# Performance work log

Measured on AMD Instinct MI355X. Metric: run time of the kernel, lower is better.

The kernel has to match this reference:

```python
import math
import jax, jax.numpy as jnp
from jax import lax
import numpy as np

D_MODEL = 1024
BATCH = 2
SEQ = 16384
DEPTH = 4

DN_ALPHA = (2.0 * DEPTH) ** 0.25
DN_BETA = (8.0 * DEPTH) ** -0.25
LN_EPS = 1e-5
RMS_EPS = 1e-6
ROPE_THETA = 10000.0
QBLK = 128
ADA_SCALE = 0.2
MLA_HEADS = 8
MLA_NOPE = 64
MLA_ROPE = 32
MLA_V = 64
MLA_Q_RANK = 3 * D_MODEL // 8
MLA_KV_RANK = D_MODEL // 4
SWA_HEADS = 8
SWA_KV_HEADS = 2
SWA_HD = 64
SWA_WINDOW = 128
RET_HEADS = 4
RET_DK = 128
RET_DV = 128
RET_CHUNK = 128
S5_WIDTH = D_MODEL // 2
S5_GROUP = 16
S5_GROUPS = S5_WIDTH // S5_GROUP
S5_STATE = 64
D_FF = 4 * D_MODEL
N_EVEN = (DEPTH + 1) // 2
N_ODD = DEPTH // 2
ATT_IN = MLA_Q_RANK + MLA_KV_RANK + MLA_ROPE + SWA_HEADS * SWA_HD + 2 * SWA_KV_HEADS * SWA_HD
ATT_OUT = MLA_HEADS * MLA_V + SWA_HEADS * SWA_HD
REC_IN = RET_HEADS * (2 * RET_DK + 2 * RET_DV) + S5_WIDTH
REC_OUT = RET_HEADS * RET_DV + S5_WIDTH


def layer_norm(x, g, b):
    xf = x.astype(jnp.float32)
    mu = jnp.mean(xf, axis=-1, keepdims=True)
    var = jnp.mean(jnp.square(xf - mu), axis=-1, keepdims=True)
    return ((xf - mu) * lax.rsqrt(var + LN_EPS)).astype(x.dtype) * g + b


def rms_norm(x, g):
    xf = x.astype(jnp.float32)
    return (xf * lax.rsqrt(jnp.mean(xf * xf, axis=-1, keepdims=True) + RMS_EPS)).astype(x.dtype) * g


def rope_tables(seq, dim):
    inv = ROPE_THETA ** (-jnp.arange(0, dim, 2, dtype=jnp.float32) / dim)
    ang = jnp.arange(seq, dtype=jnp.float32)[:, None] * inv[None, :]
    return jnp.cos(ang), jnp.sin(ang)


def apply_rope(x, cos, sin):
    x1, x2 = jnp.split(x, 2, axis=-1)
    out = jnp.concatenate([x1 * cos - x2 * sin, x2 * cos + x1 * sin], axis=-1)
    return out.astype(x.dtype)


def adaln(cond, w, b):
    mod = (cond @ w + b)[:, None, :]
    return jnp.split(mod, 3, axis=-1)


def mla_attention(c_q, c_kv, k_rope_in, q_norm, w_uq, kv_norm, w_ukv, cos, sin):
    B, S, _ = c_q.shape
    H = MLA_HEADS
    q = (rms_norm(c_q, q_norm) @ w_uq).reshape(B, S, H, MLA_NOPE + MLA_ROPE)
    q_nope = q[..., :MLA_NOPE]
    q_rope = apply_rope(q[..., MLA_NOPE:], cos[:, None], sin[:, None])
    kv = (rms_norm(c_kv, kv_norm) @ w_ukv).reshape(B, S, H, MLA_NOPE + MLA_V)
    k_nope, v = kv[..., :MLA_NOPE], kv[..., MLA_NOPE:]
    k_rope = apply_rope(k_rope_in, cos, sin)
    scale = (MLA_NOPE + MLA_ROPE) ** -0.5
    nq = S // QBLK
    qn_blk = q_nope.reshape(B, nq, QBLK, H, MLA_NOPE).transpose(1, 0, 2, 3, 4)
    qr_blk = q_rope.reshape(B, nq, QBLK, H, MLA_ROPE).transpose(1, 0, 2, 3, 4)
    kpos = jnp.arange(S)

    def block(args):
        qn, qr, i = args
        s = jnp.einsum('bqhd,bkhd->bhqk', qn, k_nope) + jnp.einsum('bqhr,bkr->bhqk', qr, k_rope)
        s = s.astype(jnp.float32) * scale
        qpos = i * QBLK + jnp.arange(QBLK)
        s = jnp.where(kpos[None, :] <= qpos[:, None], s, -jnp.inf)
        p = jax.nn.softmax(s, axis=-1).astype(v.dtype)
        return jnp.einsum('bhqk,bkhe->bqhe', p, v)

    o = lax.map(block, (qn_blk, qr_blk, jnp.arange(nq)))
    return o.transpose(1, 0, 2, 3, 4).reshape(B, S, H * MLA_V)


def swa_attention(q, k, v, sinks, cos, sin):
    B, S, _ = q.shape
    KV, HD, W = SWA_KV_HEADS, SWA_HD, SWA_WINDOW
    G = SWA_HEADS // KV
    q = apply_rope(q.reshape(B, S, KV, G, HD), cos[:, None, None], sin[:, None, None])
    k = apply_rope(k.reshape(B, S, KV, HD), cos[:, None], sin[:, None])
    v = v.reshape(B, S, KV, HD)
    nb = S // W
    qb = q.reshape(B, nb, W, KV, G, HD)
    kb = k.reshape(B, nb, W, KV, HD)
    vb = v.reshape(B, nb, W, KV, HD)
    shift = lambda t: jnp.concatenate([jnp.zeros_like(t[:, :1]), t[:, :-1]], axis=1)
    kc = jnp.concatenate([shift(kb), kb], axis=2)
    vc = jnp.concatenate([shift(vb), vb], axis=2)
    s = jnp.einsum('bnqhgd,bnshd->bnhgqs', qb, kc).astype(jnp.float32) * HD ** -0.5
    i = jnp.arange(W)[:, None]
    j = jnp.arange(2 * W)[None, :]
    band = (j > i) & (j <= i + W)
    blk = jnp.arange(nb)[:, None, None]
    valid = band[None] & ((blk > 0) | (j[None] >= W))
    s = jnp.where(valid[None, :, None, None], s, -jnp.inf)
    sink = sinks.astype(jnp.float32).reshape(KV, G)[None, None, :, :, None, None]
    m = jnp.maximum(jnp.max(s, axis=-1, keepdims=True), sink)
    p = jnp.exp(s - m)
    p = (p / (jnp.sum(p, axis=-1, keepdims=True) + jnp.exp(sink - m))).astype(v.dtype)
    o = jnp.einsum('bnhgqs,bnshd->bnqhgd', p, vc)
    return o.reshape(B, S, SWA_HEADS * HD)


def retention(q, k, v, g, cos, sin):
    B, S, _ = q.shape
    H, DK, DV, C = RET_HEADS, RET_DK, RET_DV, RET_CHUNK
    q = apply_rope(q.reshape(B, S, H, DK), cos[:, None], sin[:, None]).astype(jnp.float32)
    k = apply_rope(k.reshape(B, S, H, DK), cos[:, None], sin[:, None]).astype(jnp.float32) * DK ** -0.5
    v = v.reshape(B, S, H, DV).astype(jnp.float32)
    nc = S // C
    log_gamma = jnp.log(1.0 - 2.0 ** (-5.0 - jnp.arange(H, dtype=jnp.float32)))
    idx = jnp.arange(C, dtype=jnp.float32)
    diff = idx[:, None] - idx[None, :]
    decay = jnp.where(diff >= 0, jnp.exp(log_gamma[:, None, None] * jnp.maximum(diff, 0.0)), 0.0)
    qc = q.reshape(B, nc, C, H, DK)
    kc = k.reshape(B, nc, C, H, DK)
    vc = v.reshape(B, nc, C, H, DV)
    sc = jnp.einsum('bnihd,bnjhd->bnhij', qc, kc) * decay[None, None]
    intra = jnp.einsum('bnhij,bnjhe->bnihe', sc, vc)
    to_end = jnp.exp(log_gamma[:, None] * (C - 1.0 - idx)[None, :])
    kd = kc * to_end.T[None, None, :, :, None]
    U = jnp.einsum('bnjhd,bnjhe->nbhde', kd, vc)
    chunk_decay = jnp.exp(log_gamma * C)[None, :, None, None]

    def step(state, u):
        return chunk_decay * state + u, state

    _, s_prev = lax.scan(step, jnp.zeros((B, H, DK, DV), jnp.float32), U)
    from_start = jnp.exp((idx + 1.0)[:, None] * log_gamma[None, :])
    cross = jnp.einsum('bnihd,nbhde->bnihe', qc, s_prev) * from_start[None, None, :, :, None]
    o = (intra + cross).reshape(B, S, H, DV)
    mu = jnp.mean(o, axis=-1, keepdims=True)
    var = jnp.mean(jnp.square(o - mu), axis=-1, keepdims=True)
    o = ((o - mu) * lax.rsqrt(var + LN_EPS)).reshape(B, S, H * DV)
    return (jax.nn.silu(g.astype(jnp.float32)) * o).astype(g.dtype)


def s5_layer(u, a_re, a_im, log_step, b_re, b_im, c_re, c_im, d, glu_w, glu_b):
    B, S, W = u.shape
    G, P, N = S5_GROUPS, S5_GROUP, S5_STATE
    uf = u.astype(jnp.float32).reshape(B, S, G, P)
    dt = jnp.exp(log_step.astype(jnp.float32))[:, None]
    lr, li = a_re.astype(jnp.float32), a_im.astype(jnp.float32)
    mag = jnp.exp(lr * dt)
    ar, ai = mag * jnp.cos(li * dt), mag * jnp.sin(li * dt)
    den = lr * lr + li * li
    cr = ((ar - 1.0) * lr + ai * li) / den
    ci = (ai * lr - (ar - 1.0) * li) / den
    br, bi = b_re.astype(jnp.float32), b_im.astype(jnp.float32)
    bbar_r = cr[..., None] * br - ci[..., None] * bi
    bbar_i = cr[..., None] * bi + ci[..., None] * br
    bu_r = jnp.einsum('bsgp,gnp->bsgn', uf, bbar_r)
    bu_i = jnp.einsum('bsgp,gnp->bsgn', uf, bbar_i)
    a_r = jnp.broadcast_to(ar, (1, S, G, N))
    a_i = jnp.broadcast_to(ai, (1, S, G, N))

    def combine(e1, e2):
        a1r, a1i, b1r, b1i = e1
        a2r, a2i, b2r, b2i = e2
        return (a2r * a1r - a2i * a1i, a2r * a1i + a2i * a1r,
                a2r * b1r - a2i * b1i + b2r, a2r * b1i + a2i * b1r + b2i)

    _, _, xr, xi = lax.associative_scan(combine, (a_r, a_i, bu_r, bu_i), axis=1)
    y = (jnp.einsum('bsgn,gpn->bsgp', xr, c_re.astype(jnp.float32))
         - jnp.einsum('bsgn,gpn->bsgp', xi, c_im.astype(jnp.float32)))
    y = (y.reshape(B, S, W) + d * uf.reshape(B, S, W)).astype(u.dtype)
    y = jax.nn.gelu(y)
    return y * jax.nn.sigmoid(y @ glu_w + glu_b)


def attention_mixer(h, w_in, q_norm, w_uq, kv_norm, w_ukv, sinks, w_out, rope_mla, rope_swa):
    z = h @ w_in
    sizes = [MLA_Q_RANK, MLA_KV_RANK, MLA_ROPE, SWA_HEADS * SWA_HD, SWA_KV_HEADS * SWA_HD]
    c_q, c_kv, k_rope, sq, sk, sv = jnp.split(z, np.cumsum(sizes).tolist(), axis=-1)
    o_a = mla_attention(c_q, c_kv, k_rope, q_norm, w_uq, kv_norm, w_ukv, *rope_mla)
    o_b = swa_attention(sq, sk, sv, sinks, *rope_swa)
    return jnp.concatenate([o_a, o_b], axis=-1) @ w_out


def recurrent_mixer(h, w_in, a_re, a_im, log_step, b_re, b_im, c_re, c_im, d, glu_w, glu_b, w_out, rope_ret):
    z = h @ w_in
    sizes = [RET_HEADS * RET_DK, RET_HEADS * RET_DK, RET_HEADS * RET_DV, RET_HEADS * RET_DV]
    rq, rk, rv, rg, u = jnp.split(z, np.cumsum(sizes).tolist(), axis=-1)
    o_c = retention(rq, rk, rv, rg, *rope_ret)
    o_d = s5_layer(u, a_re, a_im, log_step, b_re, b_im, c_re, c_im, d, glu_w, glu_b)
    return jnp.concatenate([o_c, o_d], axis=-1) @ w_out


def setup_inputs(seed: int = 0) -> dict:
    key = jax.random.key(seed)
    ks = iter(jax.random.split(key, 32))
    f32 = jnp.float32
    nrm = lambda shape, scale: jax.random.normal(next(ks), shape, f32) * scale
    G, P, N = S5_GROUPS, S5_GROUP, S5_STATE
    return {
        'x': nrm((BATCH, SEQ, D_MODEL), 1.0),
        'c': nrm((BATCH, D_MODEL), 1.0),
        'ada_w': nrm((DEPTH, 2, D_MODEL, 3 * D_MODEL), ADA_SCALE * D_MODEL ** -0.5),
        'ada_b': nrm((DEPTH, 2, 3 * D_MODEL), 0.01),
        'ln_g': 1.0 + nrm((DEPTH, 2, D_MODEL), 0.02),
        'ln_b': nrm((DEPTH, 2, D_MODEL), 0.02),
        'att_w_in': nrm((N_EVEN, D_MODEL, ATT_IN), D_MODEL ** -0.5),
        'mla_q_norm': 1.0 + nrm((N_EVEN, MLA_Q_RANK), 0.02),
        'mla_w_uq': nrm((N_EVEN, MLA_Q_RANK, MLA_HEADS * (MLA_NOPE + MLA_ROPE)), MLA_Q_RANK ** -0.5),
        'mla_kv_norm': 1.0 + nrm((N_EVEN, MLA_KV_RANK), 0.02),
        'mla_w_ukv': nrm((N_EVEN, MLA_KV_RANK, MLA_HEADS * (MLA_NOPE + MLA_V)), MLA_KV_RANK ** -0.5),
        'swa_sinks': nrm((N_EVEN, SWA_HEADS), 0.5),
        'att_w_out': nrm((N_EVEN, ATT_OUT, D_MODEL), DN_BETA * ATT_OUT ** -0.5),
        'rec_w_in': nrm((N_ODD, D_MODEL, REC_IN), D_MODEL ** -0.5),
        's5_a_re': -0.5 + nrm((N_ODD, G, N), 0.01),
        's5_a_im': jnp.pi * jnp.arange(N, dtype=f32)[None, None, :] + nrm((N_ODD, G, N), 0.01),
        's5_log_step': jax.random.uniform(next(ks), (N_ODD, G), f32, math.log(1e-3), math.log(1e-1)),
        's5_b_re': nrm((N_ODD, G, N, P), (2.0 * P) ** -0.5),
# ... rest of the reference not shown
```

## Files before the change

### kernel.hip

```cpp
#include <hip/hip_runtime.h>
#include <hip/hip_cooperative_groups.h>
#include <cstdio>
namespace cg = cooperative_groups;

typedef unsigned short u16;
using bf16x8 = __attribute__((ext_vector_type(8))) short;
using f32x16 = __attribute__((ext_vector_type(16))) float;
using u32x4 = __attribute__((ext_vector_type(4))) unsigned;
typedef __attribute__((address_space(3))) unsigned lds_u32;
using f32x4 = __attribute__((ext_vector_type(4))) float;
#define DI __device__ __forceinline__
#define MFMA(a, b, c) __builtin_amdgcn_mfma_f32_32x32x16_bf16((a), (b), (c), 0, 0, 0)

constexpr int T_ = 32768, S_ = 16384;
constexpr float LOG2E = 1.4426950408889634f;
constexpr float DN_ALPHA = 1.6817928305074290f;
constexpr float MLA_QSCALE = 0.10206207261596575f * LOG2E;
constexpr float SWA_QSCALE = 0.125f * LOG2E;
constexpr float RET_KSCALE = 0.08838834764831845f;
constexpr int LDH = 1088, LDHID = 4160, LDW1 = 1088, LDW2 = 4160, LDV = S_ + 64, LDKB = 832, LDZR = 2112, LDYT = 576, LDGLU = 576;

constexpr size_t OFF_MOD = 0;
constexpr size_t OFF_CTR = OFF_MOD + 8 * 2 * 3072 * 4;
constexpr size_t OFF_BAR = OFF_CTR + 256;
// ... 703 lines not shown
    if (kt + 2 < ntile) MGLOAD(0, kt + 2);
    __builtin_amdgcn_sched_barrier(0);
    compute(kt, 0); compute(kt, 1);
    MSWRITE(1, 1);
    __syncthreads();
    if (kt + 3 < ntile) MGLOAD(1, kt + 3);
    __builtin_amdgcn_sched_barrier(0);
    compute(kt + 1, 0); compute(kt + 1, 1);
    if (kt + 2 < ntile) MSWRITE(0, 0);
    __syncthreads();
  }
#undef MGLOAD
#undef MSWRITE
  l += __shfl_xor(l, 32);
  const float inv = 1.f / l;
#pragma unroll
  for (int mt = 0; mt < 2; ++mt)
#pragma unroll
    for (int qd = 0; qd < 4; ++qd) {
      const int e0 = mt * 32 + 8 * qd + 4 * hf;
      uint2 ov;
      ov.x = pack2(ot[mt][4 * qd + 0] * inv, ot[mt][4 * qd + 1] * inv);
      ov.y = pack2(ot[mt][4 * qd + 2] * inv, ot[mt][4 * qd + 3] * inv);
      *(uint2*)(o + tq * LDH + h * 64 + e0) = ov;
    }
}

DI void swa_item(const Params& p, int j, int b, int nblk, int kvh, char* smem) {
  const int tid = opqv(threadIdx.x) & 255, lane = tid & 63, w = tid >> 6, l32 = lane & 31, hf = lane >> 5;
  char* ws = opq(p.ws);
  const u16* SQ = (const u16*)(ws + OFF_SQ); const u16* SK = (const u16*)(ws + OFF_SK); const u16* SV = (const u16*)(ws + OFF_SV);
  u16* o = (u16*)(ws + OFF_OE);
  char* sk = smem; char* sv = smem + 256 * 144;
  const int ws0 = 128 * (nblk - 1);
#pragma unroll
  for (int i = 0; i < 8; ++i) {
    const int c = tid + 256 * i, row = c >> 3, ch = c & 7, pos = ws0 + row;
    uint4 kv = make_uint4(0, 0, 0, 0), vv = make_uint4(0, 0, 0, 0);
    if (pos >= 0) {
      kv = *(const uint4*)(SK + ((size_t)b * S_ + pos) * 128 + kvh * 64 + ch * 8);
      vv = *(const uint4*)(SV + ((size_t)b * S_ + pos) * 128 + kvh * 64 + ch * 8);
    }
    *(uint4*)(sk + row * 144 + ch * 16) = kv;
    char* vb = sv + (ch * 8) * 528 + row * 2;
    *(u16*)(vb + 0 * 528) = (u16)(vv.x & 0xffffu); *(u16*)(vb + 1 * 528) = (u16)(vv.x >> 16);
    *(u16*)(vb + 2 * 528) = (u16)(vv.y & 0xffffu); *(u16*)(vb + 3 * 528) = (u16)(vv.y >> 16);
    *(u16*)(vb + 4 * 528) = (u16)(vv.z & 0xffffu); *(u16*)(vb + 5 * 528) = (u16)(vv.z >> 16);
    *(u16*)(vb + 6 * 528) = (u16)(vv.w & 0xffffu); *(u16*)(vb + 7 * 528) = (u16)(vv.w >> 16);
  }
  __syncthreads();
  const size_t tq = (size_t)b * S_ + nblk * 128 + w * 32 + l32;
  const int qloc = 128 + w * 32 + l32;
#pragma unroll 1
  for (int g = 0; g < 4; ++g) {
    const int head = kvh * 4 + g;
    bf16x8 qf[4];
#pragma unroll
    for (int s = 0; s < 4; ++s) qf[s] = *(const bf16x8*)(SQ + tq * 512 + head * 64 + s * 16 + hf * 8);
    f32x16 st[5];
    const float sink2 = p.swa_sinks[j * 8 + head] * LOG2E;
    float mx = sink2;
#pragma unroll
    for (int tt = 0; tt < 5; ++tt) {
      const int kb = w * 32 + tt * 32;
      st[tt] = zero16();
#pragma unroll
      for (int s = 0; s < 4; ++s) {
        const bf16x8 kf = *(const bf16x8*)(sk + (kb + l32) * 144 + (s * 16 + hf * 8) * 2);
        st[tt] = MFMA(kf, qf[s], st[tt]);
      }
#pragma unroll
      for (int r = 0; r < 16; ++r) {
        const int kloc = kb + crow(r, hf);
        const bool valid = (kloc <= qloc) && (kloc > qloc - 128) && (ws0 + kloc >= 0);
        const float v = valid ? st[tt][r] : -1e30f;
        st[tt][r] = v; mx = fmaxf(mx, v);
      }
    }
    mx = fmaxf(mx, __shfl_xor(mx, 32));
    float ps = 0.f;
#pragma unroll
    for (int tt = 0; tt < 5; ++tt)
#pragma unroll
      for (int r = 0; r < 16; ++r) { const float pv = ex2(st[tt][r] - mx); st[tt][r] = pv; ps += pv; }
    ps += __shfl_xor(ps, 32);
    const float inv = 1.f / (ps + ex2(sink2 - mx));
    f32x16 ot[2]; ot[0] = zero16(); ot[1] = zero16();
#pragma unroll
    for (int tt = 0; tt < 5; ++tt) {
      const int kb = w * 32 + tt * 32;
#pragma unroll
      for (int s = 0; s < 2; ++s) {
        const bf16x8 pf = pack8(st[tt], s);
#pragma unroll
        for (int mt = 0; mt < 2; ++mt) {
          const char* vp = sv + (mt * 32 + l32) * 528 + (kb + s * 16 + hf * 4) * 2;
          const bf16x8 vf = join8(*(const uint2*)vp, *(const uint2*)(vp + 16));
          ot[mt] = MFMA(vf, pf, ot[mt]);
        }
      }
    }
#pragma unroll
    for (int mt = 0; mt < 2; ++mt)
#pragma unroll
      for (int qd = 0; qd < 4; ++qd) {
        const int e0 = mt * 32 + 8 * qd + 4 * hf;
        uint2 ov;
        ov.x = pack2(ot[mt][4 * qd + 0] * inv, ot[mt][4 * qd + 1] * inv);
        ov.y = pack2(ot[mt][4 * qd + 2] * inv, ot[mt][4 * qd + 3] * inv);
        *(uint2*)(o + tq * LDH + 512 + head * 64 + e0) = ov;
      }
  }
  __syncthreads();
}

DI void attn_phase(const Params& p, int j, int ctr_idx, char* smem) {
  __shared__ int s_item;
  const int xcd = blockIdx.x & 7;
  int* ctr = (int*)(p.ws + OFF_CTR) + 16 + ctr_idx * 8 + xcd;
  const int nmla = 128, nswa = 32;
  const int half = opqv(threadIdx.x) >> 8;
  char* sm = smem + half * HALF_SMEM;
  for (;;) {
    __syncthreads();
    if (threadIdx.x == 0) s_item = atomicAdd(ctr, 1);
    __syncthreads();
    const int it = s_item;
    if (it >= nmla + nswa) break;
    if (it < nmla) {
      const int qb = 63 - (it >> 1), bh = xcd * 2 + (it & 1);
      mla_item(p, qb, bh >> 3, bh & 7, smem);
    } else {
      const int k = (xcd * nswa + (it - nmla)) * 2 + half;
      swa_item(p, j, k >> 8, (k >> 1) & 127, k & 1, sm);
    }
  }
}

DI void rec_in_phase(const Params& p, int j, char* smem) {
  const int tid = opqv(threadIdx.x), lane = tid & 63, w = tid >> 6, wm = w >> 2, wn = w & 3, l32 = lane & 31, hf = lane >> 5;
  char* ws = opq(p.ws);
  const u16* A = (const u16*)(ws + OFF_HY);
  const u16* Wt = (const u16*)(ws + OFF_W_RECIN) + (size_t)j * 2560 * LDW1;
  u16* zr = (u16*)(ws + OFF_ZR); u16* ug = (u16*)(ws + OFF_UG);
  const float2* rt128 = (const float2*)(ws + OFF_RT128);
  const int nN = 10;
  for (int lt = blockIdx.x >> 3; lt < 16 * nN; lt += gridDim.x >> 3) {
    int mt, nt; tile_map(lt, 16, nN, 16, 2, mt, nt);
    const int m0 = mt * 256, n0 = nt * 256;
    gemm_tile(A + (size_t)m0 * LDH, LDH, 16, nullptr, 0, 0, Wt + (size_t)n0 * LDW1, LDW1, smem, [&](f32x16(&acc)[2][2], int moff) {
      const int m0_ = m0 + moff;
      int l32_ = l32, hf_ = hf; asm volatile("" : "+v"(l32_), "+v"(hf_));
      const int C64 = n0 + wn * 64;
#pragma unroll
      for (int i = 0; i < 2; ++i) {
        const int rb = m0_ + wm * 64 + i * 32;
        if (C64 < 1024) {
          const int fi = ((C64 & 127) >> 1) + l32_, cbase = C64 & ~127;
          const float sc = (C64 >= 512) ? RET_KSCALE : 1.f;
#pragma unroll
          for (int r = 0; r < 16; ++r) {
            const int t = rb + crow(r, hf_), pos = t & (S_ - 1);
            const float2 cs = rt128[pos * 64 + fi];
            const float x1 = acc[i][0][r], x2 = acc[i][1][r];
            zr[(size_t)t * LDZR + cbase + fi] = f2bf((x1 * cs.x - x2 * cs.y) * sc);
            zr[(size_t)t * LDZR + cbase + 64 + fi] = f2bf((x2 * cs.x + x1 * cs.y) * sc);
          }
        } else if (C64 < 2048) {
#pragma unroll
          for (int jn = 0; jn < 2; ++jn)
#pragma unroll
            for (int r = 0; r < 16; ++r) zr[(size_t)(rb + crow(r, hf_)) * LDZR + C64 + jn * 32 + l32_] = f2bf(acc[i][jn][r]);
        } else {
#pragma unroll
          for (int jn = 0; jn < 2; ++jn) {
            const int cl = C64 - 2048 + jn * 32 + l32_, g = cl >> 4, pp = cl & 15;
#pragma unroll
            for (int r = 0; r < 16; ++r) ug[((size_t)g * T_ + rb + crow(r, hf_)) * 16 + pp] = f2bf(acc[i][jn][r]);
          }
        }
      }
    });
  }
}

DI void s5_fill(const Params& p, int j) {
  const int tid = opqv(threadIdx.x), nb = gridDim.x, bid = blockIdx.x;
  char* ws = opq(p.ws);
  const float4* s5z = (const float4*)(ws + OFF_S5Z) + j * 2048; const float2* bbar = (const float2*)(ws + OFF_BBAR) + j * 2048 * 16;
  const float* ktab = (const float*)(ws + OFF_KTAB) + (size_t)j * 32 * 32 * 256;
  u16* WE = (u16*)(ws + OFF_WE); u16* WY = (u16*)(ws + OFF_WY);
  for (int idx = bid * NTHR + tid; idx < 32 * 256 * 512; idx += nb * NTHR) {
    const int g = idx >> 17, n2 = (idx >> 9) & 255, k = idx & 511, jj = k >> 4, q = k & 15, n = n2 & 63;
    if (n2 >= 128) { WE[idx] = 0; continue; }
    const float4 z = s5z[g * 64 + n];
    const float d = (float)(31 - jj);
    const float mg = expf(d * z.x), ang = d * z.y; float sn_, cs_; sincos_(ang, sn_, cs_);
    const float er = mg * cs_, ei = mg * sn_;
    const float2 bb = bbar[(g * 64 + n) * 16 + q];
    const float v = (n2 < 64) ? (er * bb.x - ei * bb.y) : (er * bb.y + ei * bb.x);
    WE[idx] = f2bf(v);
  }
  for (int idx = bid * NTHR + tid; idx < 32 * 512 * 640; idx += nb * NTHR) {
    const int g = idx / (512 * 640), rem = idx - g * (512 * 640), mrow = rem / 640, k = rem - mrow * 640;
    const int i = mrow >> 4, pp = mrow & 15;
    float v;
    if (k < 512) {
      const int jj = k >> 4, q = k & 15, d = i - jj;
      v = (d >= 0) ? ktab[(g * 32 + d) * 256 + pp * 16 + q] : 0.f;
      if (d == 0 && q == pp) v += p.s5_d[j * 512 + g * 16 + pp];
    } else {
      const int n2 = k - 512, n = n2 & 63;
      const float4 z = s5z[g * 64 + n];
      const float d = (float)(i + 1);
      const float mg = expf(d * z.x), ang = d * z.y; float sn_, cs_; sincos_(ang, sn_, cs_);
    const float er = mg * cs_, ei = mg * sn_;
      const float cr = p.s5_c_re[((j * 32 + g) * 16 + pp) * 64 + n], ci = p.s5_c_im[((j * 32 + g) * 16 + pp) * 64 + n];
      v = (n2 < 64) ? (cr * er - ci * ei) : -(cr * ei + ci * er);
    }
    WY[idx] = f2bf(v);
  }
}

DI void ret_u_item(const Params& p, int b, int n, int h, char* smem) {
  const int tid = opqv(threadIdx.x) & 255, lane = tid & 63, w = tid >> 6, wm = w >> 1, wn = w & 1, l32 = lane & 31, hf = lane >> 5;
  char* ws = opq(p.ws);
  const u16* zr = (const u16*)(ws + OFF_ZR); float* U = (float*)(ws + OFF_UO);
  char* sKt = smem; char* sVt = smem + 128 * 272;
  const size_t t0 = (size_t)b * S_ + n * 128;
  const float lg = lg2gamma(h);
#pragma unroll
  for (int i = 0; i < 8; ++i) {
    const int c = tid + 256 * i, row = c >> 4, ch = c & 15;
    const uint4 kv = *(const uint4*)(zr + (t0 + row) * LDZR + 512 + h * 128 + ch * 8);
    const uint4 vv = *(const uint4*)(zr + (t0 + row) * LDZR + 1024 + h * 128 + ch * 8);
    const float te = ex2((float)(127 - row) * lg);
    char* kb = sKt + (ch * 8) * 272 + row * 2; char* vb = sVt + (ch * 8) * 272 + row * 2;
    *(u16*)(kb + 0 * 272) = f2bf(bf2f(kv.x & 0xffffu) * te); *(u16*)(kb + 1 * 272) = f2bf(bf2f(kv.x >> 16) * te);
    *(u16*)(kb + 2 * 272) = f2bf(bf2f(kv.y & 0xffffu) * te); *(u16*)(kb + 3 * 272) = f2bf(bf2f(kv.y >> 16) * te);
    *(u16*)(kb + 4 * 272) = f2bf(bf2f(kv.z & 0xffffu) * te); *(u16*)(kb + 5 * 272) = f2bf(bf2f(kv.z >> 16) * te);
    *(u16*)(kb + 6 * 272) = f2bf(bf2f(kv.w & 0xffffu) * te); *(u16*)(kb + 7 * 272) = f2bf(bf2f(kv.w >> 16) * te);
    *(u16*)(vb + 0 * 272) = (u16)(vv.x & 0xffffu); *(u16*)(vb + 1 * 272) = (u16)(vv.x >> 16);
    *(u16*)(vb + 2 * 272) = (u16)(vv.y & 0xffffu); *(u16*)(vb + 3 * 272) = (u16)(vv.y >> 16);
    *(u16*)(vb + 4 * 272) = (u16)(vv.z & 0xffffu); *(u16*)(vb + 5 * 272) = (u16)(vv.z >> 16);
    *(u16*)(vb + 6 * 272) = (u16)(vv.w & 0xffffu); *(u16*)(vb + 7 * 272) = (u16)(vv.w >> 16);
  }
  __syncthreads();
  f32x16 acc[2][2];
#pragma unroll
  for (int i = 0; i < 2; ++i)
#pragma unroll
    for (int jn = 0; jn < 2; ++jn) acc[i][jn] = zero16();
#pragma unroll
  for (int s = 0; s < 8; ++s) {
    bf16x8 af[2], bfr[2];
#pragma unroll
    for (int i = 0; i < 2; ++i) af[i] = *(const bf16x8*)(sVt + (wm * 64 + i * 32 + l32) * 272 + (s * 16 + hf * 8) * 2);
#pragma unroll
    for (int jn = 0; jn < 2; ++jn) bfr[jn] = *(const bf16x8*)(sKt + (wn * 64 + jn * 32 + l32) * 272 + (s * 16 + hf * 8) * 2);
#pragma unroll
    for (int i = 0; i < 2; ++i)
#pragma unroll
      for (int jn = 0; jn < 2; ++jn) acc[i][jn] = MFMA(af[i], bfr[jn], acc[i][jn]);
  }
  float* Ub = U + ((size_t)((b * 4 + h) * 128 + n)) * 16384;
#pragma unroll
  for (int i = 0; i < 2; ++i)
#pragma unroll
    for (int jn = 0; jn < 2; ++jn)
#pragma unroll
      for (int r = 0; r < 16; ++r) Ub[(wm * 64 + i * 32 + crow(r, hf)) * 128 + wn * 64 + jn * 32 + l32] = acc[i][jn][r];
  __syncthreads();
}

DI void rec_state_phase(const Params& p, int j, char* smem) {
  const int tid = opqv(threadIdx.x), lane = tid & 63, w = tid >> 6, wm = w >> 2, wn = w & 3, l32 = lane & 31, hf = lane >> 5;
  char* ws = opq(p.ws);
  {
    const int half = opqv(threadIdx.x) >> 8;
    char* sm = smem + half * HALF_SMEM;
    for (int it = blockIdx.x; it < 512; it += gridDim.x) { const int item = it * 2 + half; ret_u_item(p, item >> 9, (item >> 2) & 127, item & 3, sm); }
  }
  for (int it = blockIdx.x; it < 128; it += gridDim.x) {
    const int g = it >> 2, mt = it & 3, m0 = mt * 256;
    const u16* A = (const u16*)(ws + OFF_UG) + (size_t)g * T_ * 16 + (size_t)m0 * 512;
    const u16* Bt = (const u16*)(ws + OFF_WE) + (size_t)g * 256 * 512;
    float* E = (float*)(ws + OFF_EB) + (size_t)g * 1024 * 128;
    gemm_tile(A, 512, 8, nullptr, 0, 0, Bt, 512, smem, [&](f32x16(&acc)[2][2], int moff) {
      int l32_ = l32, hf_ = hf; asm volatile("" : "+v"(l32_), "+v"(hf_));
      const int m0_ = m0 + moff;
      if (wn < 2) {
#pragma unroll
        for (int i = 0; i < 2; ++i)
#pragma unroll
          for (int jn = 0; jn < 2; ++jn)
#pragma unroll
            for (int r = 0; r < 16; ++r)
              E[(size_t)(m0_ + wm * 64 + i * 32 + crow(r, hf_)) * 128 + wn * 64 + jn * 32 + l32_] = acc[i][jn][r];
      }
    });
  }
}

DI void scan_phase(const Params& p, int j) {
  const int tid = opqv(threadIdx.x) & 255;
  char* ws = opq(p.ws);
  for (int vb = blockIdx.x * 2 + (opqv(threadIdx.x) >> 8); vb < 128 + 16; vb += gridDim.x * 2) {
    if (vb < 128) {
      const int idx = vb * 256 + tid, bh = idx >> 12, e4 = (idx & 4095) * 4, h = bh & 3;
      const float cd = ex2(128.f * lg2gamma(h));
      const float* U = (const float*)(ws + OFF_UO) + (size_t)bh * 128 * 16384 + e4;
      u16* Sp = (u16*)(ws + OFF_SP) + (size_t)bh * 128 * 16384 + e4;
      float4 S = make_float4(0, 0, 0, 0);
      for (int n0 = 0; n0 < 128; n0 += 16) {
        f32x4 u[16];
#pragma unroll
        for (int k = 0; k < 16; ++k) u[k] = *(const f32x4*)(U + (size_t)(n0 + k) * 16384);
#pragma unroll
        for (int k = 0; k < 16; ++k) {
          *(uint2*)(Sp + (size_t)(n0 + k) * 16384) = make_uint2(pack2(S.x, S.y), pack2(S.z, S.w));
          S.x = cd * S.x + u[k].x; S.y = cd * S.y + u[k].y; S.z = cd * S.z + u[k].z; S.w = cd * S.w + u[k].w;
        }
      }
    } else {
      const int idx = (vb - 128) * 256 + tid, b = idx >> 11, g = (idx >> 6) & 31, n = idx & 63;
      const float4 z = ((const float4*)(ws + OFF_S5Z))[(j * 32 + g) * 64 + n];
      const float mg = expf(32.f * z.x), ang = 32.f * z.y; float sn_, cs_; sincos_(ang, sn_, cs_);
      const float a32r = mg * cs_, a32i = mg * sn_;
      const float* E = (const float*)(ws + OFF_EB) + ((size_t)g * 1024 + b * 512) * 128;
      u16* Xp = (u16*)(ws + OFF_XP) + ((size_t)g * 1024 + b * 512) * 128;
      float xr = 0.f, xi = 0.f;
      for (int c0 = 0; c0 < 512; c0 += 32) {
        float er[32], ei[32];
#pragma unroll
        for (int k = 0; k < 32; ++k) { er[k] = E[(c0 + k) * 128 + n]; ei[k] = E[(c0 + k) * 128 + 64 + n]; }
#pragma unroll
        for (int k = 0; k < 32; ++k) {
          Xp[(c0 + k) * 128 + n] = f2bf(xr); Xp[(c0 + k) * 128 + 64 + n] = f2bf(xi);
          const float nr = a32r * xr - a32i * xi + er[k], ni = a32r * xi + a32i * xr + ei[k];
          xr = nr; xi = ni;
        }
      }
    }
  }
}

DI void ret_out_item(const Params& p, int b, int n, int h, char* smem) {
  const int tid = opqv(threadIdx.x) & 255, lane = tid & 63, w = tid >> 6, l32 = lane & 31, hf = lane >> 5;
  char* ws = opq(p.ws);
  const u16* zr = (const u16*)(ws + OFF_ZR); u16* o = (u16*)(ws + OFF_UO);
  char* sK = smem; char* sVt = smem + 128 * 272;
  const size_t t0 = (size_t)b * S_ + n * 128;
  const float lg = lg2gamma(h);
#pragma unroll
  for (int i = 0; i < 8; ++i) {
    const int c = tid + 256 * i, row = c >> 4, ch = c & 15;
    const uint4 kv = *(const uint4*)(zr + (t0 + row) * LDZR + 512 + h * 128 + ch * 8);
    const uint4 vv = *(const uint4*)(zr + (t0 + row) * LDZR + 1024 + h * 128 + ch * 8);
    *(uint4*)(sK + row * 272 + ch * 16) = kv;
    char* vb = sVt + (ch * 8) * 272 + row * 2;
    *(u16*)(vb + 0 * 272) = (u16)(vv.x & 0xffffu); *(u16*)(vb + 1 * 272) = (u16)(vv.x >> 16);
    *(u16*)(vb + 2 * 272) = (u16)(vv.y & 0xffffu); *(u16*)(vb + 3 * 272) = (u16)(vv.y >> 16);
    *(u16*)(vb + 4 * 272) = (u16)(vv.z & 0xffffu); *(u16*)(vb + 5 * 272) = (u16)(vv.z >> 16);
    *(u16*)(vb + 6 * 272) = (u16)(vv.w & 0xffffu); *(u16*)(vb + 7 * 272) = (u16)(vv.w >> 16);
  }
  __syncthreads();
  const size_t tq = t0 + w * 32 + l32;
  const int qi = w * 32 + l32;
  bf16x8 qf[8];
#pragma unroll
  for (int s = 0; s < 8; ++s) qf[s] = *(const bf16x8*)(zr + tq * LDZR + h * 128 + s * 16 + hf * 8);
  f32x16 ot[4];
  const u16* Sp = (const u16*)(ws + OFF_SP) + ((size_t)((b * 4 + h) * 128 + n)) * 16384;
#pragma unroll
  for (int mt = 0; mt < 4; ++mt) {
    ot[mt] = zero16();
#pragma unroll
    for (int s = 0; s < 8; ++s) {
      const bf16x8 sf = *(const bf16x8*)(Sp + (mt * 32 + l32) * 128 + s * 16 + hf * 8);
      ot[mt] = MFMA(sf, qf[s], ot[mt]);
    }
  }
  const float fs = ex2((float)(qi + 1) * lg);
#pragma unroll
  for (int mt = 0; mt < 4; ++mt)
#pragma unroll
    for (int r = 0; r < 16; ++r) ot[mt][r] *= fs;
#pragma unroll
  for (int tt = 0; tt < 4; ++tt) {
    if (tt <= w) {
      f32x16 st = zero16();
#pragma unroll
      for (int s = 0; s < 8; ++s) {
        const bf16x8 kf = *(const bf16x8*)(sK + (tt * 32 + l32) * 272 + (s * 16 + hf * 8) * 2);
        st = MFMA(kf, qf[s], st);
      }
#pragma unroll
      for (int r = 0; r < 16; ++r) {
        const int dd = qi - (tt * 32 + crow(r, hf));
        st[r] = (dd >= 0) ? st[r] * ex2((float)dd * lg) : 0.f;
      }
#pragma unroll
      for (int s2 = 0; s2 < 2; ++s2) {
        const bf16x8 pf = pack8(st, s2);
#pragma unroll
        for (int mt = 0; mt < 4; ++mt) {
          const char* vp = sVt + (mt * 32 + l32) * 272 + (tt * 32 + s2 * 16 + hf * 4) * 2;
          const bf16x8 vf = join8(*(const uint2*)vp, *(const uint2*)(vp + 16));
          ot[mt] = MFMA(vf, pf, ot[mt]);
        }
      }
    }
  }
  float sum = 0.f;
#pragma unroll
  for (int mt = 0; mt < 4; ++mt)
#pragma unroll
    for (int r = 0; r < 16; ++r) sum += ot[mt][r];
  sum += __shfl_xor(sum, 32);
  const float mean = sum * (1.f / 128.f);
  float vs = 0.f;
#pragma unroll
  for (int mt = 0; mt < 4; ++mt)
#pragma unroll
    for (int r = 0; r < 16; ++r) { const float d = ot[mt][r] - mean; vs += d * d; }
  vs += __shfl_xor(vs, 32);
  const float rstd = rsqrtf(vs * (1.f / 128.f) + 1e-5f);
#pragma unroll
  for (int mt = 0; mt < 4; ++mt)
#pragma unroll
    for (int qd = 0; qd < 4; ++qd) {
      const int e0 = mt * 32 + 8 * qd + 4 * hf;
      const uint2 gv = *(const uint2*)(zr + tq * LDZR + 1536 + h * 128 + e0);
      const float g0 = bf2f(gv.x & 0xffffu), g1 = bf2f(gv.x >> 16), g2 = bf2f(gv.y & 0xffffu), g3 = bf2f(gv.y >> 16);
      const float o0 = g0 / (1.f + __expf(-g0)) * (ot[mt][4 * qd + 0] - mean) * rstd;
      const float o1 = g1 / (1.f + __expf(-g1)) * (ot[mt][4 * qd + 1] - mean) * rstd;
      const float o2 = g2 / (1.f + __expf(-g2)) * (ot[mt][4 * qd + 2] - mean) * rstd;
      const float o3 = g3 / (1.f + __expf(-g3)) * (ot[mt][4 * qd + 3] - mean) * rstd;
      *(uint2*)(o + tq * LDH + h * 128 + e0) = make_uint2(pack2(o0, o1), pack2(o2, o3));
    }
  __syncthreads();
}

DI float gelu_tanh(float y) {
  const float u = 0.7978845608028654f * (y + 0.044715f * y * y * y);
  const float e = __expf(2.f * u);
  const float th = 1.f - 2.f / (e + 1.f);
  return 0.5f * y * (1.f + th);
}

DI void rec_out_phase(const Params& p, int j, char* smem) {
  const int tid = opqv(threadIdx.x), lane = tid & 63, w = tid >> 6, wm = w >> 2, wn = w & 3, l32 = lane & 31, hf = lane >> 5;
  char* ws = opq(p.ws);
  {
    const int half = opqv(threadIdx.x) >> 8;
    char* sm = smem + half * HALF_SMEM;
    for (int it = blockIdx.x; it < 512; it += gridDim.x) { const int item = it * 2 + half; ret_out_item(p, item >> 9, (item >> 2) & 127, item & 3, sm); }
  }
  for (int it = blockIdx.x; it < 256; it += gridDim.x) {
    {
      const int k = it, g = k >> 3, mt = (k >> 1) & 3, nt = k & 1, m0 = mt * 256, n0 = nt * 256;
      const u16* Ug = (const u16*)(ws + OFF_UG) + (size_t)g * T_ * 16;
      const u16* A1 = Ug + (size_t)m0 * 512;
      const u16* A2 = (const u16*)(ws + OFF_XP) + ((size_t)g * 1024 + m0) * 128;
      const u16* Bt = (const u16*)(ws + OFF_WY) + ((size_t)g * 512 + n0) * 640;
      u16* yt = (u16*)(ws + OFF_YT);
      gemm_tile(A1, 512, 8, A2, 128, 2, Bt, 640, smem, [&](f32x16(&acc)[2][2], int moff) {
      const int m0_ = m0 + moff;
      int l32_ = l32, hf_ = hf; asm volatile("" : "+v"(l32_), "+v"(hf_));
#pragma unroll
        for (int i = 0; i < 2; ++i)
#pragma unroll
          for (int jn = 0; jn < 2; ++jn)
#pragma unroll
            for (int r = 0; r < 16; ++r) {
              const int R = m0_ + wm * 64 + i * 32 + crow(r, hf_), col = n0 + wn * 64 + jn * 32 + l32_;
              const int ii = col >> 4, pp = col & 15;
              const size_t t = (size_t)R * 32 + ii;
              const float y = acc[i][jn][r];
              yt[t * LDYT + g * 16 + pp] = f2bf(gelu_tanh(y));
            }
      });
    }
  }
}

DI void glu_phase(const Params& p, int j, char* smem) {
  const int tid = opqv(threadIdx.x), lane = tid & 63, w = tid >> 6, wm = w >> 2, wn = w & 3, l32 = lane & 31, hf = lane >> 5;
  char* ws = opq(p.ws);
  const u16* yt = (const u16*)(ws + OFF_YT);
  const u16* Wt = (const u16*)(ws + OFF_W_GLU) + (size_t)j * 512 * LDGLU;
  u16* o = (u16*)(ws + OFF_UO);
  const float* gb = p.s5_glu_b + j * 512;
  const int nN = 2;
  for (int lt = blockIdx.x >> 3; lt < 16 * nN; lt += gridDim.x >> 3) {
    int mt, nt; tile_map(lt, 16, nN, 16, 2, mt, nt);
    const int m0 = mt * 256, n0 = nt * 256;
    gemm_tile(yt + (size_t)m0 * LDYT, LDYT, 8, nullptr, 0, 0, Wt + (size_t)n0 * LDGLU, LDGLU, smem, [&](f32x16(&acc)[2][2], int moff) {
      const int m0_ = m0 + moff;
      int l32_ = l32, hf_ = hf; asm volatile("" : "+v"(l32_), "+v"(hf_));
#pragma unroll
      for (int i = 0; i < 2; ++i)
#pragma unroll
        for (int jn = 0; jn < 2; ++jn)
#pragma unroll
          for (int r = 0; r < 16; ++r) {
            const int row = m0_ + wm * 64 + i * 32 + crow(r, hf_), col = n0 + wn * 64 + jn * 32 + l32_;
            const float gt = acc[i][jn][r] + gb[col];
            const float y = bf2f(yt[(size_t)row * LDYT + col]);
            o[(size_t)row * LDH + 512 + col] = f2bf(y / (1.f + __expf(-gt)));
          }
    });
  }
}

DI void run_phase(const Params& p, int ph, char* smem, int rep) {
  char* ws = opq(p.ws);
  if (ph == 0) { phase0(p, smem); return; }
  if (ph == 1) { phase1(p); return; }
  const int q = ph - 2, pair = q / 18, r = q % 18;
  const bool odd = r >= 8;
  const int k = odd ? r - 8 : r;
  const int l = pair * 2 + (odd ? 1 : 0), j = pair;
  int op = 2, pm = 0, ls = 0;
  if (!odd) {
    if (k == 3) { op = 0; pm = 0; } else if (k == 5) { op = 0; pm = 1; } else if (k == 6) { op = 0; pm = 2; }
    else if (k == 4) { op = 1; ls = 2 * l; } else if (k == 7) { op = 1; ls = 2 * l + 1; }
  } else {
    if (k == 5) { op = 0; pm = 0; } else if (k == 7) { op = 0; pm = 1; } else if (k == 8) { op = 0; pm = 2; }
    else if (k == 6) { op = 1; ls = 2 * l; } else if (k == 9) { op = 1; ls = 2 * l + 1; }
  }
  if (op == 0) {
    const u16* A; const u16* W; u16* C; int K, N, mode, lda, ldb, ldc;
    if (pm == 0) {
      A = (const u16*)(ws + (odd ? OFF_UO : OFF_OE)); lda = LDH;
      W = (const u16*)(ws + (odd ? OFF_W_RECOUT : OFF_W_ATTOUT)) + (size_t)j * 1024 * LDW1; ldb = LDW1;
      C = (u16*)(ws + OFF_HY); ldc = LDH; K = 1024; N = 1024; mode = 0;
    } else if (pm == 1) {
      A = (const u16*)(ws + OFF_HY); lda = LDH; W = (const u16*)(ws + OFF_W1) + (size_t)l * 4096 * LDW1; ldb = LDW1;
      C = (u16*)(ws + OFF_HID); ldc = LDHID; K = 1024; N = 4096; mode = 1;
    } else {
      A = (const u16*)(ws + OFF_HID); lda = LDHID; W = (const u16*)(ws + OFF_W2) + (size_t)l * 1024 * LDW2; ldb = LDW2;
      C = (u16*)(ws + OFF_HY); ldc = LDH; K = 4096; N = 1024; mode = 0;
    }
#ifdef PROBE_VARIANT
    if (rep) gemm_plain<PROBE_VARIANT>(A, lda, K, W, ldb, N, C, ldc, mode, smem); else
#endif
    gemm_plain<0>(A, lda, K, W, ldb, N, C, ldc, mode, smem);
  } else if (op == 1) {
    ln_phase(p, ls);
  } else if (!odd) {
    if (k == 0) att_in_phase(p, j, smem);
    else if (k == 1) qkv_phase(p, j, smem);
    else attn_phase(p, j, j + 4 * rep, smem);
  } else {
    if (k == 0) { rec_in_phase(p, j, smem); s5_fill(p, j); }
    else if (k == 1) rec_state_phase(p, j, smem);
    else if (k == 2) scan_phase(p, j);
    else if (k == 3) rec_out_phase(p, j, smem);
    else glu_phase(p, j, smem);
  }
}

__global__ void __launch_bounds__(512, 2) mega_kernel(Params p, int ph0, int ph1) {
  extern __shared__ __attribute__((aligned(16))) char smem[];
  cg::grid_group grid = cg::this_grid();
  __shared__ uint4 xb_words;
  if (threadIdx.x == 0) xb_words = make_uint4(0u, 0u, 0u, 0u);
  __syncthreads();
  XcdBarrier xb = xcd_barrier_post((unsigned*)(p.ws + OFF_BAR), (volatile LAS unsigned*)&xb_words);
  for (int ph = ph0; ph < ph1; ++ph) {
    run_phase(p, ph, smem, 0);
#ifdef PROBE_MASK
    if (ph >= 2 && ((PROBE_MASK >> ((ph - 2) % 18)) & 1)) { xcd_barrier(xb); run_phase(p, ph, smem, 1); }
#endif
    if (ph + 1 < ph1) { if (ph == ph0) grid.sync(); else xcd_barrier(xb); }
  }
}

__global__ void fail_fill(float* out, int n) {
  int i = blockIdx.x * 256 + threadIdx.x;
  if (i < n) out[i] = 0.f;
}

extern "C" void kernel_launch(void* const* d_in, const int* in_sizes, int n_in, void* d_out, int out_size, void* d_ws,
                              size_t ws_size, hipStream_t stream) {
  Params p{};
  const float** fp = (const float**)&p;
  for (int i = 0; i < 27; ++i) fp[i] = (const float*)d_in[i];
  p.out = (float*)d_out;
  p.ws = (char*)d_ws;
  if (ws_size < WS_NEED) {
    fail_fill<<<(out_size + 255) / 256, 256, 0, stream>>>((float*)d_out, out_size);
    return;
  }
  static int grid_blocks = 0;
  if (!grid_blocks) {
    hipFuncSetAttribute((const void*)mega_kernel, hipFuncAttributeMaxDynamicSharedMemorySize, SMEM_BYTES);
    int dev = 0, cus = 0, per_cu = 0;
    hipGetDevice(&dev);
    hipDeviceGetAttribute(&cus, hipDeviceAttributeMultiprocessorCount, dev);
    hipOccupancyMaxActiveBlocksPerMultiprocessor(&per_cu, mega_kernel, NTHR, SMEM_BYTES);
    if (per_cu > 1) per_cu = 1;
    if (per_cu < 1) per_cu = 1;
    grid_blocks = cus * per_cu;
  }
  (void)hipMemsetAsync((char*)d_ws + OFF_BAR, 0, XCD_BAR_WORDS * 4, stream);
  int ph0 = 0, ph1 = NPHASE;
  void* args[] = {&p, &ph0, &ph1};
  hipError_t e = hipLaunchCooperativeKernel((void*)mega_kernel, dim3(grid_blocks), dim3(NTHR), args, SMEM_BYTES, stream);
  if (e != hipSuccess) fprintf(stderr, "cooperative launch failed: %s (grid %d)\n", hipGetErrorString(e), grid_blocks);
}
static_assert(WS_NEED <= (size_t)536870912, "workspace budget exceeded");
```

Measured before the change: 7.757 ms.

## Parallelize S5 chunk-state scan across eight segments per block

The S5 inter-chunk scan used to run 512 sequential steps per (batch, group, state) thread. It now splits each sequence into eight 64-step segments, one per wavefront, and first computes each segment's local end state. It then combines the segment states through LDS using a precomputed 64th power of the transition, and finally rescans each segment to write outputs. This trades a shorter serial dependency chain and more active threads for reading E twice and adding block-level barriers; the retention scan is also remapped to one block iteration per item pair.

```diff
diff --git a/kernel.hip b/kernel.hip
--- a/kernel.hip
+++ b/kernel.hip
@@ -1029,11 +1029,13 @@
   }
 }
 
-DI void scan_phase(const Params& p, int j) {
-  const int tid = opqv(threadIdx.x) & 255;
-  char* ws = opq(p.ws);
-  for (int vb = blockIdx.x * 2 + (opqv(threadIdx.x) >> 8); vb < 128 + 16; vb += gridDim.x * 2) {
-    if (vb < 128) {
+DI void scan_phase(const Params& p, int j, char* smem) {
+  const int tfull = opqv(threadIdx.x);
+  const int tid = tfull & 255, half = tfull >> 8;
+  char* ws = opq(p.ws);
+  for (int it = blockIdx.x; it < 128; it += gridDim.x) {
+    if (it < 64) {
+      const int vb = it * 2 + half;
       const int idx = vb * 256 + tid, bh = idx >> 12, e4 = (idx & 4095) * 4, h = bh & 3;
       const float cd = ex2(128.f * lg2gamma(h));
       const float* U = (const float*)(ws + OFF_UO) + (size_t)bh * 128 * 16384 + e4;
@@ -1050,24 +1052,47 @@
         }
       }
     } else {
-      const int idx = (vb - 128) * 256 + tid, b = idx >> 11, g = (idx >> 6) & 31, n = idx & 63;
+      const int bg = it - 64, b = bg >> 5, g = bg & 31, n = tfull & 63, seg = tfull >> 6;
       const float4 z = ((const float4*)(ws + OFF_S5Z))[(j * 32 + g) * 64 + n];
       const float mg = expf(32.f * z.x), ang = 32.f * z.y; float sn_, cs_; sincos_(ang, sn_, cs_);
-      const float a32r = mg * cs_, a32i = mg * sn_;
-      const float* E = (const float*)(ws + OFF_EB) + ((size_t)g * 1024 + b * 512) * 128;
-      u16* Xp = (u16*)(ws + OFF_XP) + ((size_t)g * 1024 + b * 512) * 128;
+      const float ar = mg * cs_, ai = mg * sn_;
+      float br = ar, bi = ai;
+#pragma unroll
+      for (int t = 0; t < 6; ++t) { const float nr = br * br - bi * bi, ni = 2.f * br * bi; br = nr; bi = ni; }
+      const float* E = (const float*)(ws + OFF_EB) + ((size_t)g * 1024 + b * 512 + seg * 64) * 128;
+      u16* Xp = (u16*)(ws + OFF_XP) + ((size_t)g * 1024 + b * 512 + seg * 64) * 128;
+      float2* Ls = (float2*)smem;
       float xr = 0.f, xi = 0.f;
-      for (int c0 = 0; c0 < 512; c0 += 32) {
+      for (int c0 = 0; c0 < 64; c0 += 32) {
+        float er[32], ei[32];
+#pragma unroll
+        for (int k = 0; k < 32; ++k) { er[k] = E[(c0 + k) * 128 + n]; ei[k] = E[(c0 + k) * 128 + 64 + n]; }
+#pragma unroll
+        for (int k = 0; k < 32; ++k) {
+          const float nr = ar * xr - ai * xi + er[k], ni = ar * xi + ai * xr + ei[k];
+          xr = nr; xi = ni;
+        }
+      }
+      Ls[seg * 64 + n] = make_float2(xr, xi);
+      __syncthreads();
+      xr = 0.f; xi = 0.f;
+      for (int s2 = 0; s2 < seg; ++s2) {
+        const float2 L = Ls[s2 * 64 + n];
+        const float nr = br * xr - bi * xi + L.x, ni = br * xi + bi * xr + L.y;
+        xr = nr; xi = ni;
+      }
+      for (int c0 = 0; c0 < 64; c0 += 32) {
         float er[32], ei[32];
 #pragma unroll
         for (int k = 0; k < 32; ++k) { er[k] = E[(c0 + k) * 128 + n]; ei[k] = E[(c0 + k) * 128 + 64 + n]; }
 #pragma unroll
         for (int k = 0; k < 32; ++k) {
           Xp[(c0 + k) * 128 + n] = f2bf(xr); Xp[(c0 + k) * 128 + 64 + n] = f2bf(xi);
-          const float nr = a32r * xr - a32i * xi + er[k], ni = a32r * xi + a32i * xr + ei[k];
+          const float nr = ar * xr - ai * xi + er[k], ni = ar * xi + ai * xr + ei[k];
           xr = nr; xi = ni;
         }
       }
+      __syncthreads();
     }
   }
 }
@@ -1283,7 +1308,7 @@
   } else {
     if (k == 0) { rec_in_phase(p, j, smem); s5_fill(p, j); }
     else if (k == 1) rec_state_phase(p, j, smem);
-    else if (k == 2) scan_phase(p, j);
+    else if (k == 2) scan_phase(p, j, smem);
     else if (k == 3) rec_out_phase(p, j, smem);
     else glu_phase(p, j, smem);
   }
```

Result: no change. 7.725 ms (-0.4%).
